# Optimization experiments

Hardware: AMD Instinct MI355X
Metric: run time of the kernel (lower is better)

Reference implementation:

```python
"""Hybrid decoder block: parallel gated differential-attention and gated-linear-attention branches.

Inputs: x (BATCH, SEQ, D_MODEL) float32 plus learned parameters (per-layer tensors stacked on a
leading DEPTH axis). Sixteen learned meta tokens are prepended (positions 0..15), the layer stack
runs over SEQ+16 positions causally, a final RMSNorm is applied and the meta positions are dropped.
Output: (BATCH, SEQ, D_MODEL).
"""
import math
import jax, jax.numpy as jnp
from jax import lax
import numpy as np

D_MODEL = 1024
BATCH = 4
SEQ = 4096
DEPTH = 1

N_META = 16
ROPE_THETA = 500000.0
NORM_EPS = 1e-5

DA_HEADS = 8
DA_HEAD_DIM = 64
DA_V_DIM = 2 * DA_HEAD_DIM
DA_QK_WIDTH = DA_HEADS * 2 * DA_HEAD_DIM
DA_WIDTH = DA_HEADS * DA_V_DIM
DA_ROT_DIM = DA_HEAD_DIM // 4
Q_BLOCK = 128

GLA_HEADS = 4
GLA_KEY_DIM = D_MODEL // 2
GLA_VAL_DIM = D_MODEL
GLA_DK = GLA_KEY_DIM // GLA_HEADS
GLA_DV = GLA_VAL_DIM // GLA_HEADS
GLA_GATE_RANK = 16
GLA_GATE_NORMALIZER = 16.0
GLA_CHUNK = 64

IN_SPLITS = (DA_QK_WIDTH, DA_QK_WIDTH, DA_WIDTH, DA_WIDTH,
             GLA_KEY_DIM, GLA_KEY_DIM, GLA_VAL_DIM, GLA_VAL_DIM,
             GLA_GATE_RANK,
             D_MODEL, D_MODEL)
W_IN_COLS = 4 * 1024 + 512 + 512 + 1024 + 1024 + 16 + 2 * 1024


def rms_norm(x, w, eps=NORM_EPS):
    xf = x.astype(jnp.float32)
    y = xf * lax.rsqrt(jnp.mean(xf * xf, axis=-1, keepdims=True) + eps)
    return (y * w.astype(jnp.float32)).astype(x.dtype)


def partial_rope(x, pos):
    half = DA_ROT_DIM // 2
    inv_freq = ROPE_THETA ** (-jnp.arange(half, dtype=jnp.float32) / half)
    ang = pos.astype(jnp.float32)[:, None] * inv_freq[None, :]
    cos, sin = jnp.cos(ang), jnp.sin(ang)
    xr = x[..., :DA_ROT_DIM].astype(jnp.float32)
    x1, x2 = xr[..., :half], xr[..., half:]
    rot = jnp.concatenate([x1 * cos - x2 * sin, x2 * cos + x1 * sin], axis=-1).astype(x.dtype)
    return jnp.concatenate([rot, x[..., DA_ROT_DIM:]], axis=-1)


def diff_attn_block(q1, q2, q_pos, k1, k2, v, k_pos, lam):
    scale = DA_HEAD_DIM ** -0.5
    mask = k_pos[None, :] <= q_pos[:, None]

    def probs(q, k):
        s = jnp.einsum("bhqd,bhkd->bhqk", q, k).astype(jnp.float32) * scale
        return jax.nn.softmax(jnp.where(mask, s, -jnp.inf), axis=-1)

    p = probs(q1, k1) - lam * probs(q2, k2)
    return jnp.einsum("bhqk,bhkv->bhqv", p.astype(v.dtype), v)


def diff_attention(q1, q2, k1, k2, v, pos, lam):
    B, H, L, d = q1.shape
    S = L - N_META
    nb = S // Q_BLOCK
    o_meta = diff_attn_block(q1[:, :, :N_META], q2[:, :, :N_META], pos[:N_META],
                             k1[:, :, :N_META], k2[:, :, :N_META], v[:, :, :N_META],
                             pos[:N_META], lam)

    def blocks(t):
        return t[:, :, N_META:].reshape(B, H, nb, Q_BLOCK, t.shape[-1]).transpose(2, 0, 1, 3, 4)

    pos_b = pos[N_META:].reshape(nb, Q_BLOCK)
    o_real = lax.map(lambda a: diff_attn_block(a[0], a[1], a[2], k1, k2, v, pos, lam),
                     (blocks(q1), blocks(q2), pos_b))
    o_real = o_real.transpose(1, 2, 0, 3, 4).reshape(B, H, S, v.shape[-1])
    return jnp.concatenate([o_meta, o_real], axis=2)


def gla_chunk(state, q, k, v, lg):
    f32 = jnp.float32
    C = q.shape[2]
    qf = q.astype(f32) * (GLA_DK ** -0.5)
    kf, vf = k.astype(f32), v.astype(f32)
    b = jnp.cumsum(lg.astype(f32), axis=2)
    causal = jnp.tril(jnp.ones((C, C), dtype=bool))[None, None, :, :, None]
    decay = jnp.exp(jnp.where(causal, b[:, :, :, None, :] - b[:, :, None, :, :], -jnp.inf))
    a = jnp.einsum("bhtc,bhjc,bhtjc->bhtj", qf, kf, decay)
    o = (jnp.einsum("bhtj,bhjv->bhtv", a, vf)
         + jnp.einsum("bhtc,bhcv->bhtv", qf * jnp.exp(b), state))
    b_last = b[:, :, -1]
    new_state = (jnp.exp(b_last)[..., None] * state
                 + jnp.einsum("bhjc,bhjv->bhcv", kf * jnp.exp(b_last[:, :, None, :] - b), vf))
    return new_state, o.astype(v.dtype)


def gla(q, k, v, lg):
    B, H, L, _ = q.shape
    S = L - N_META
    nc = S // GLA_CHUNK
    s0 = jnp.zeros((B, H, GLA_DK, GLA_DV), jnp.float32)
    s1, o_meta = gla_chunk(s0, q[:, :, :N_META], k[:, :, :N_META], v[:, :, :N_META], lg[:, :, :N_META])

    def chunks(t):
        return t[:, :, N_META:].reshape(B, H, nc, GLA_CHUNK, t.shape[-1]).transpose(2, 0, 1, 3, 4)

    _, o_real = lax.scan(lambda st, xs: gla_chunk(st, *xs), s1,
                         (chunks(q), chunks(k), chunks(v), chunks(lg)))
    o_real = o_real.transpose(1, 2, 0, 3, 4).reshape(B, H, S, GLA_DV)
    return jnp.concatenate([o_meta, o_real], axis=2)


def hybrid_layer(h, pos, lam_init, norm_w, w_in, lam_q1, lam_k1, lam_q2, lam_k2, da_subln_w,
                 gla_gate_w2, gla_gate_b, gla_norm_w, w_branch_a, w_branch_b, w_out):
    B, L, _ = h.shape
    u = rms_norm(h, norm_w)
    proj = u @ w_in
    (a_q, a_k, a_v, a_z, g_q, g_k, g_v, g_z, g_lr, gate_a, gate_b) = jnp.split(
        proj, list(np.cumsum(IN_SPLITS)[:-1]), axis=-1)

    qa = a_q.reshape(B, L, DA_HEADS, 2, DA_HEAD_DIM).transpose(3, 0, 2, 1, 4)
    ka = a_k.reshape(B, L, DA_HEADS, 2, DA_HEAD_DIM).transpose(3, 0, 2, 1, 4)
    va = a_v.reshape(B, L, DA_HEADS, DA_V_DIM).transpose(0, 2, 1, 3)
    q1, q2 = partial_rope(qa[0], pos), partial_rope(qa[1], pos)
    k1, k2 = partial_rope(ka[0], pos), partial_rope(ka[1], pos)
    lam = (jnp.exp(jnp.sum(lam_q1.astype(jnp.float32) * lam_k1.astype(jnp.float32)))
           - jnp.exp(jnp.sum(lam_q2.astype(jnp.float32) * lam_k2.astype(jnp.float32)))
           + lam_init)
    o_a = diff_attention(q1, q2, k1, k2, va, pos, lam)
    o_a = rms_norm(o_a, da_subln_w) * (1.0 - lam_init)
    o_a = o_a.transpose(0, 2, 1, 3).reshape(B, L, DA_WIDTH) * jax.nn.silu(a_z)
    y_a = o_a @ w_branch_a

    qb = g_q.reshape(B, L, GLA_HEADS, GLA_DK).transpose(0, 2, 1, 3)
    kb = g_k.reshape(B, L, GLA_HEADS, GLA_DK).transpose(0, 2, 1, 3)
    vb = g_v.reshape(B, L, GLA_HEADS, GLA_DV).transpose(0, 2, 1, 3)
    gk = (g_lr @ gla_gate_w2 + gla_gate_b).astype(jnp.float32)
    lg = (jax.nn.log_sigmoid(gk) / GLA_GATE_NORMALIZER).reshape(B, L, GLA_HEADS, GLA_DK).transpose(0, 2, 1, 3)
    o_b = rms_norm(gla(qb, kb, vb, lg), gla_norm_w)
    o_b = o_b.transpose(0, 2, 1, 3).reshape(B, L, GLA_VAL_DIM) * jax.nn.silu(g_z)
    y_b = o_b @ w_branch_b

    merged = jax.nn.sigmoid(gate_a) * y_a + jax.nn.sigmoid(gate_b) * y_b
    return h + merged @ w_out


def setup_inputs(seed: int = 0) -> dict:
    key = jax.random.key(seed)
    ks = jax.random.split(key, 17)
    f32 = jnp.float32
    n = lambda k, shape, s: jax.random.normal(k, shape, f32) * s
    return {
        "x": n(ks[0], (BATCH, SEQ, D_MODEL), 1.0),
        "meta_tokens": n(ks[1], (N_META, D_MODEL), 1.0),
        "norm_w": 1.0 + n(ks[2], (DEPTH, D_MODEL), 0.02),
        "w_in": n(ks[3], (DEPTH, D_MODEL, W_IN_COLS), D_MODEL ** -0.5),
        "lam_q1": n(ks[4], (DEPTH, DA_HEAD_DIM), 0.1),
        "lam_k1": n(ks[5], (DEPTH, DA_HEAD_DIM), 0.1),
        "lam_q2": n(ks[6], (DEPTH, DA_HEAD_DIM), 0.1),
        "lam_k2": n(ks[7], (DEPTH, DA_HEAD_DIM), 0.1),
        "da_subln_w": 1.0 + n(ks[8], (DEPTH, DA_V_DIM), 0.02),
        "gla_gate_w2": n(ks[9], (DEPTH, GLA_GATE_RANK, GLA_KEY_DIM), GLA_GATE_RANK ** -0.5),
        "gla_gate_b": n(ks[10], (DEPTH, GLA_KEY_DIM), 0.01),
        "gla_norm_w": 1.0 + n(ks[11], (DEPTH, GLA_DV), 0.02),
        "w_branch_a": n(ks[12], (DEPTH, DA_WIDTH, D_MODEL), DA_WIDTH ** -0.5),
        "w_branch_b": n(ks[13], (DEPTH, GLA_VAL_DIM, D_MODEL), GLA_VAL_DIM ** -0.5),
        "w_out": n(ks[14], (DEPTH, D_MODEL, D_MODEL), D_MODEL ** -0.5),
        "final_norm_w": 1.0 + n(ks[15], (D_MODEL,), 0.02),
    }


def reference(x, meta_tokens, norm_w, w_in, lam_q1, lam_k1, lam_q2, lam_k2, da_subln_w,
              gla_gate_w2, gla_gate_b, gla_norm_w, w_branch_a, w_branch_b, w_out, final_norm_w):
    B, S, D = x.shape
    meta = jnp.broadcast_to(meta_tokens.astype(x.dtype)[None], (B, N_META, D))
    h = jnp.concatenate([meta, x], axis=1)
    pos = jnp.arange(N_META + S, dtype=jnp.int32)
    for layer in range(DEPTH):
        lam_init = 0.8 - 0.6 * math.exp(-0.3 * layer)
        h = hybrid_layer(h, pos, lam_init, norm_w[layer], w_in[layer], lam_q1[layer], lam_k1[layer],
                         lam_q2[layer], lam_k2[layer], da_subln_w[layer], gla_gate_w2[layer],
                         gla_gate_b[layer], gla_norm_w[layer], w_branch_a[layer], w_branch_b[layer],
                         w_out[layer])
    return rms_norm(h, final_norm_w)[:, N_META:]
```

## Files before the change

kernel.hip:

```cpp
#include <hip/hip_runtime.h>
#include <hip/hip_cooperative_groups.h>
#include <cstdio>
#include <cstdint>
namespace cg = cooperative_groups;

#ifndef MULTI_LAUNCH
#define MULTI_LAUNCH 0
#endif
#ifndef PROBE_REP
#define PROBE_REP 0
#endif

typedef unsigned short bf16_t;
typedef short bf16x8 __attribute__((ext_vector_type(8)));
typedef float f32x4 __attribute__((ext_vector_type(4)));
typedef float f32x2 __attribute__((ext_vector_type(2)));
typedef float f32x16 __attribute__((ext_vector_type(16)));
typedef unsigned u32x4 __attribute__((ext_vector_type(4)));
typedef unsigned u32x2 __attribute__((ext_vector_type(2)));
typedef __bf16 bfv2 __attribute__((ext_vector_type(2)));

#define DI __device__ __forceinline__
#define MFMA32(a, b, c) __builtin_amdgcn_mfma_f32_32x32x16_bf16((a), (b), (c), 0, 0, 0)
#define MFMA16(a, b, c) __builtin_amdgcn_mfma_f32_16x16x32_bf16((a), (b), (c), 0, 0, 0)
// ... 451 lines not shown
    const bf16_t* ap = xb + (row0 + l15) * 1024 + khalf * 512 + 8 * g;
    const bf16_t* bp = wt + (size_t)l15 * 1024 + khalf * 512 + 8 * g;
    f32x4 acc = (f32x4){0.f, 0.f, 0.f, 0.f};
#pragma unroll 4
    for (int ks = 0; ks < 16; ++ks) {
        const bf16x8 a = *(const bf16x8*)(ap + ks * 32), bb = *(const bf16x8*)(bp + ks * 32);
        acc = MFMA16(a, bb, acc);
    }
    f32x4* red = (f32x4*)lds;
    __syncthreads();
    if (khalf == 1) red[rtile * 64 + lane] = acc;
    __syncthreads();
    if (khalf == 0) {
        const f32x4 o = red[rtile * 64 + lane];
        const float* rstd = (const float*)(p.ws + OFF_RSTD);
        bf16_t* glr = (bf16_t*)(p.ws + OFF_GLR);
#pragma unroll
        for (int i = 0; i < 4; ++i) {
            const size_t row = row0 + 4 * g + i;
            glr[row * 16 + l15] = f2bf((acc[i] + o[i]) * rstd[row]);
        }
    }
    __syncthreads();
}

DI void p1_meta_job(const Params& p, unsigned char* lds, int job) {
    const int tid = opaque_tid(), lane = tid & 63, wave = tid >> 6, l15 = lane & 15, g = lane >> 4;
    int c0;
    if (job < 64) c0 = 1024 + job * 16;
    else if (job < 128) c0 = 2048 + (job - 64) * 16;
    else if (job < 160) c0 = 4608 + (job - 128) * 16;
    else if (job < 224) c0 = 5120 + (job - 160) * 16;
    else c0 = 9216;
    const bf16_t* xbm = (const bf16_t*)(p.ws + OFF_XBM);
    const bf16_t* wt = (const bf16_t*)(p.ws + OFF_WIN_T);
    const bf16_t* ap = xbm + (size_t)l15 * 1024 + wave * 128 + 8 * g;
    const bf16_t* bp = wt + (size_t)(c0 + l15) * 1024 + wave * 128 + 8 * g;
    f32x4 acc = (f32x4){0.f, 0.f, 0.f, 0.f};
#pragma unroll
    for (int ks = 0; ks < 4; ++ks) {
        const bf16x8 a = *(const bf16x8*)(ap + ks * 32), bb = *(const bf16x8*)(bp + ks * 32);
        acc = MFMA16(a, bb, acc);
    }
    f32x4* red = (f32x4*)lds;
    __syncthreads();
    red[wave * 64 + lane] = acc;
    __syncthreads();
    if (wave == 0) {
        f32x4 s = red[lane];
#pragma unroll
        for (int w = 1; w < 8; ++w) { const f32x4 t = red[w * 64 + lane]; s.x += t.x; s.y += t.y; s.z += t.z; s.w += t.w; }
        const float* rstd = (const float*)(p.ws + OFF_RSTD) + MROWS;
        const float* rope = (const float*)(p.ws + OFF_ROPE);
        unsigned char* ws = p.ws;
        const int col = c0 + l15;
#pragma unroll
        for (int i = 0; i < 4; ++i) {
            const int row = 4 * g + i;
            float v = s[i] * rstd[row];
            if (job < 64 && (c0 & 63) == 0) {
                const float other = __shfl_xor(v, 8);
                const float* cs = rope + ((size_t)row * 8 + (l15 & 7)) * 2;
                const float c = cs[0], sn = cs[1];
                v = (l15 < 8) ? (v * c - other * sn) : (v * c + other * sn);
            }
            const bf16_t val = f2bf(v);
            if (job < 64) ((bf16_t*)(ws + OFF_AKM))[(size_t)(48 + row) * 1024 + (col - 1024)] = val;
            else if (job < 128) { const int n = col - 2048; ((bf16_t*)(ws + OFF_AVTM))[(size_t)n * 64 + 48 + row] = val; }
            else if (job < 160) ((bf16_t*)(ws + OFF_GKM))[(size_t)row * 512 + (col - 4608)] = val;
            else if (job < 224) { const int n = col - 5120; ((bf16_t*)(ws + OFF_GVTM))[(size_t)n * 64 + 48 + row] = val; }
            else ((bf16_t*)(ws + OFF_GLRM))[row * 16 + l15] = val;
        }
    }
    __syncthreads();
}

DI void phase1(const Params& p, unsigned char* lds) {
    for (int j = blockIdx.x; j < 256; j += gridDim.x) p1_glr_job(p, lds, j);
    for (int j = blockIdx.x; j < 225; j += gridDim.x) p1_meta_job(p, lds, j);
    pg8::Gemm g; g.A = (const bf16_t*)(p.ws + OFF_XB); g.Bt = (const bf16_t*)(p.ws + OFF_WIN_T); g.M = MROWS; g.N = 9216; g.K = 1024;
    SchedP1 S; EpiInProj E; E.ws = p.ws; E.dout = (unsigned char*)p.out;
    pg8::gemm_phase<EpiInProj, SchedP1, true, true>((PG8_LAS unsigned char*)lds, g, S, E);
}

DI void phase15(const Params& p, unsigned char* lds) {
    const int tid = opaque_tid(), col = tid;
    float w2[16];
#pragma unroll
    for (int j = 0; j < 16; ++j) w2[j] = p.gate_w2[j * 512 + col];
    const float bias = p.gate_b[col];
    unsigned char* ws = p.ws;
    unsigned char* dout = (unsigned char*)p.out;
    for (int item = blockIdx.x; item < 257; item += gridDim.x) {
        const bool meta = item == 256;
        const int b = item >> 6, c = item & 63;
        const size_t row0 = (size_t)b * 4096 + c * 64;
        const bf16_t* glr = meta ? (const bf16_t*)(ws + OFF_GLRM) : (const bf16_t*)(ws + OFF_GLR) + row0 * 16;
        const int nrows = meta ? 16 : 64;
        bf16_t* qp = (bf16_t*)(dout + DO_GQ) + row0 * 512 + col;
        const bf16_t* kin = meta ? (const bf16_t*)(ws + OFF_GKM) + col : (const bf16_t*)(dout + DO_GK) + row0 * 512 + col;
        bf16_t* kout = meta ? (bf16_t*)(ws + OFF_KTM) + 48 * 512 + col : (bf16_t*)(dout + DO_GK) + row0 * 512 + col;
        bf16_t* ktt = meta ? (bf16_t*)(ws + OFF_KTTM) + (size_t)col * 64 + 48 : (bf16_t*)(ws + OFF_WIN_T) + ((size_t)b * 512 + col) * 4096 + c * 64;
        __syncthreads();
        if (tid < nrows * 2) ((u32x4*)lds)[tid] = ((const u32x4*)glr)[tid];
        __syncthreads();
        float bsum = 0.f;
        bf16_t kc[8], qc[8], kn[8], qn[8];
#pragma unroll
        for (int rr = 0; rr < 8; ++rr) { kc[rr] = kin[(size_t)rr * 512]; qc[rr] = meta ? (bf16_t)0 : qp[(size_t)rr * 512]; }
        for (int r0 = 0; r0 < nrows; r0 += 8) {
            if (r0 + 8 < nrows) {
#pragma unroll
                for (int rr = 0; rr < 8; ++rr) { kn[rr] = kin[(size_t)(r0 + 8 + rr) * 512]; qn[rr] = meta ? (bf16_t)0 : qp[(size_t)(r0 + 8 + rr) * 512]; }
            }
            float kt8[8];
#pragma unroll
            for (int rr = 0; rr < 8; ++rr) {
                const int r = r0 + rr;
                const u32x4* g4 = (const u32x4*)(lds + r * 32);
                const u32x4 ga = g4[0], gb = g4[1];
                float gk = bias;
                gk += bflo(ga.x) * w2[0] + bfhi(ga.x) * w2[1] + bflo(ga.y) * w2[2] + bfhi(ga.y) * w2[3];
                gk += bflo(ga.z) * w2[4] + bfhi(ga.z) * w2[5] + bflo(ga.w) * w2[6] + bfhi(ga.w) * w2[7];
                gk += bflo(gb.x) * w2[8] + bfhi(gb.x) * w2[9] + bflo(gb.y) * w2[10] + bfhi(gb.y) * w2[11];
                gk += bflo(gb.z) * w2[12] + bfhi(gb.z) * w2[13] + bflo(gb.w) * w2[14] + bfhi(gb.w) * w2[15];
                const float lg = (fminf(gk, 0.f) - __logf(1.0f + __expf(-fabsf(gk)))) * (1.0f / 16.0f);
                bsum += lg;
                const float eb = __expf(bsum);
                const float kt = bf2f(kc[rr]) * __builtin_amdgcn_rcpf(eb);
                kt8[rr] = kt;
                kout[(size_t)r * 512] = f2bf(kt);
                if (!meta) qp[(size_t)r * 512] = f2bf(bf2f(qc[rr]) * 0.08838834764831845f * eb);
            }
            u32x4 o; o.x = pk2(kt8[0], kt8[1]); o.y = pk2(kt8[2], kt8[3]); o.z = pk2(kt8[4], kt8[5]); o.w = pk2(kt8[6], kt8[7]);
            *(u32x4*)(ktt + r0) = o;
#pragma unroll
            for (int rr = 0; rr < 8; ++rr) { kc[rr] = kn[rr]; qc[rr] = qn[rr]; }
        }
        if (meta) {
            ((float*)(ws + OFF_DECM))[col] = expf(bsum);
            bf16_t* km = (bf16_t*)(ws + OFF_KTM);
            for (int r = 0; r < 48; ++r) km[r * 512 + col] = 0;
            u32x4 z = {0u, 0u, 0u, 0u};
            u32x4* kz = (u32x4*)((bf16_t*)(ws + OFF_KTTM) + (size_t)col * 64);
#pragma unroll
            for (int j = 0; j < 6; ++j) kz[j] = z;
        } else {
            ((float*)(ws + OFF_DEC))[((size_t)b * 64 + c) * 512 + col] = expf(bsum);
        }
    }
}

constexpr int A_KROWB = 272, A_VROWB = 144, A_KB = 64 * A_KROWB, A_VB = 128 * A_VROWB, A_STAGE = A_KB + A_VB;
DI void attn_tile(const unsigned char* sK, const unsigned char* sV, int tt, int qb, int qs, int sub, int l31, int h,
                  const bf16x8 (&qf)[4], f32x16 (&O)[4], float& m, float& l) {
    const float SC = 0.125f * 1.4426950408889634f;
    f32x16 st[2];
#pragma unroll
    for (int k2 = 0; k2 < 2; ++k2)
#pragma unroll
        for (int i = 0; i < 16; ++i) st[k2][i] = 0.f;
#pragma unroll
    for (int k2 = 0; k2 < 2; ++k2)
#pragma unroll
        for (int ks = 0; ks < 4; ++ks) {
            const bf16x8 kf = *(const bf16x8*)(sK + (k2 * 32 + l31) * A_KROWB + (sub * 64 + ks * 16 + 8 * h) * 2);
            st[k2] = MFMA32(kf, qf[ks], st[k2]);
        }
    if (tt == 0) {
#pragma unroll
        for (int i = 0; i < 16; ++i) { st[0][i] = -INFINITY; if (i < 8) st[1][i] = -INFINITY; }
    } else if (tt >= 2 * qb + 1) {
        const int kbase = (tt - 1) * 64 + 4 * h;
#pragma unroll
        for (int k2 = 0; k2 < 2; ++k2)
#pragma unroll
            for (int i = 0; i < 16; ++i) {
                const int key = kbase + k2 * 32 + (i & 3) + 8 * (i >> 2);
                if (key > qs) st[k2][i] = -INFINITY;
            }
    }
    float mx = -INFINITY;
#pragma unroll
    for (int k2 = 0; k2 < 2; ++k2)
#pragma unroll
        for (int i = 0; i < 16; ++i) mx = fmaxf(mx, st[k2][i]);
    mx = fmaxf(mx, __shfl_xor(mx, 32));
    const float mnew = fmaxf(m, mx);
    const float alpha = __builtin_amdgcn_exp2f((m - mnew) * SC);
    const float mc = mnew * SC;
    m = mnew;
    float ps = 0.f;
#pragma unroll
    for (int k2 = 0; k2 < 2; ++k2)
#pragma unroll
        for (int i = 0; i < 16; ++i) { const float pv = __builtin_amdgcn_exp2f(st[k2][i] * SC - mc); st[k2][i] = pv; ps += pv; }
    l = l * alpha + ps;
#pragma unroll
    for (int d = 0; d < 4; ++d)
#pragma unroll
        for (int i = 0; i < 16; ++i) O[d][i] *= alpha;
    bf16x8 pb[4];
#pragma unroll
    for (int k4 = 0; k4 < 4; ++k4) {
        const int k2 = k4 >> 1, o8 = 8 * (k4 & 1);
        u32x4 pk;
        pk.x = pk2(st[k2][o8 + 0], st[k2][o8 + 1]); pk.y = pk2(st[k2][o8 + 2], st[k2][o8 + 3]);
        pk.z = pk2(st[k2][o8 + 4], st[k2][o8 + 5]); pk.w = pk2(st[k2][o8 + 6], st[k2][o8 + 7]);
        pb[k4] = __builtin_bit_cast(bf16x8, pk);
    }
#pragma unroll
    for (int d = 0; d < 4; ++d)
#pragma unroll
        for (int k4 = 0; k4 < 4; ++k4) {
            const bf16x8 vv = *(const bf16x8*)(sV + (d * 32 + l31) * A_VROWB + k4 * 32 + 16 * h);
            O[d] = MFMA32(vv, pb[k4], O[d]);
        }
}

DI void attn_item(const Params& p, unsigned char* lds, int b, int hd, int qb) {
    const int tid = opaque_tid(), lane = tid & 63, wave = tid >> 6, l31 = lane & 31, h = lane >> 5;
    const int sub = wave >> 2, rt = wave & 3;
    const bf16_t* aq = (const bf16_t*)((unsigned char*)p.out + DO_AQ);
    const bf16_t* ak = (const bf16_t*)(p.ws + OFF_AK);
    const bf16_t* avT = (const bf16_t*)(p.ws + OFF_AVT);
    const bf16_t* akm = (const bf16_t*)(p.ws + OFF_AKM);
    const bf16_t* avTm = (const bf16_t*)(p.ws + OFF_AVTM);
    bf16_t* az = (bf16_t*)(p.ws + OFF_AZ);
    const int qs = qb * 128 + rt * 32 + l31;
    const size_t grow = (size_t)b * 4096 + qs;
    bf16x8 qf[4];
#pragma unroll
    for (int ks = 0; ks < 4; ++ks) qf[ks] = *(const bf16x8*)(aq + grow * 1024 + hd * 128 + sub * 64 + ks * 16 + 8 * h);
    f32x16 O[4];
#pragma unroll
    for (int d = 0; d < 4; ++d)
#pragma unroll
        for (int i = 0; i < 16; ++i) O[d][i] = 0.f;
    float m = -INFINITY, l = 0.f;
    const int T = 2 * qb + 3;
    u32x4 k0r[2], v0r[2];
    const int krow_ = tid >> 4, kc_ = tid & 15, vdv_ = tid >> 3, vc_ = tid & 7;
    const bf16_t* kp = ak + ((size_t)b * 4096 + krow_) * 1024 + hd * 128 + kc_ * 8;
    const bf16_t* vp_ = avT + ((size_t)(b * 8 + hd) * 128 + vdv_) * 4096 + vc_ * 8;
#define A_LOAD_REAL(KR, VR)                                                                                                   \
    {                                                                                                                         \
        KR[0] = *(const u32x4*)kp; KR[1] = *(const u32x4*)(kp + 32 * 1024); kp += 64 * 1024;                                  \
        VR[0] = *(const u32x4*)vp_; VR[1] = *(const u32x4*)(vp_ + (size_t)64 * 4096); vp_ += 64;                              \
    }
#define A_STORE(KR, VR, buf_)                                                                                                 \
    {                                                                                                                         \
        unsigned char* sK_ = lds + (buf_) * A_STAGE; unsigned char* sV_ = sK_ + A_KB;                                         \
        _Pragma("unroll") for (int i = 0; i < 2; ++i) { const int pi = tid + 512 * i, row = pi >> 4, c = pi & 15;              \
            *(u32x4*)(sK_ + row * A_KROWB + c * 16) = KR[i]; }                                                                \
        _Pragma("unroll") for (int i = 0; i < 2; ++i) { const int pi = tid + 512 * i, dv = pi >> 3, c = pi & 7;                \
            unsigned char* d_ = sV_ + dv * A_VROWB + (c >> 1) * 32 + 8 * (c & 1); u32x2 a_, b_; a_.x = VR[i].x; a_.y = VR[i].y; b_.x = VR[i].z; b_.y = VR[i].w; \
            *(u32x2*)d_ = a_; *(u32x2*)(d_ + 16) = b_; }                                                                      \
    }
    {
        const bf16_t* km_ = akm + (size_t)krow_ * 1024 + hd * 128 + kc_ * 8;
        k0r[0] = *(const u32x4*)km_; k0r[1] = *(const u32x4*)(km_ + 32 * 1024);
        const bf16_t* vm_ = avTm + (size_t)(hd * 128 + vdv_) * 64 + vc_ * 8;
        v0r[0] = *(const u32x4*)vm_; v0r[1] = *(const u32x4*)(vm_ + 64 * 64);
    }
    A_STORE(k0r, v0r, 0);
    __syncthreads();
    for (int tt = 0; tt < T; ++tt) {
        if (tt + 1 < T) A_LOAD_REAL(k0r, v0r);
        attn_tile(lds + (tt & 1) * A_STAGE, lds + (tt & 1) * A_STAGE + A_KB, tt, qb, qs, sub, l31, h, qf, O, m, l);
        if (tt + 1 < T) A_STORE(k0r, v0r, (tt + 1) & 1);
        __syncthreads();
    }
#undef A_LOAD_REAL
#undef A_STORE
    float lam;
    {
        const float a_ = wave_sum(p.lq1[lane] * p.lk1[lane]);
        const float b_ = wave_sum(p.lq2[lane] * p.lk2[lane]);
        lam = expf(a_) - expf(b_) + 0.2f;
    }
    const float ltot = l + __shfl_xor(l, 32);
    const float linv = 1.0f / ltot;
    float* ex = (float*)lds;
    if (sub == 1) {
#pragma unroll
        for (int d = 0; d < 4; ++d)
#pragma unroll
            for (int i = 0; i < 16; ++i) { ex[(rt * 32 + l31) * 129 + d * 32 + (i & 3) + 8 * (i >> 2) + 4 * h] = O[d][i] * linv; if (i == 15) __builtin_amdgcn_sched_barrier(0); }
    }
    __syncthreads();
    if (sub == 0) {
        float ss = 0.f;
#pragma unroll
        for (int d = 0; d < 4; ++d)
#pragma unroll
            for (int i = 0; i < 16; ++i) {
                const float o2 = ex[(rt * 32 + l31) * 129 + d * 32 + (i & 3) + 8 * (i >> 2) + 4 * h];
                const float o = O[d][i] * linv - lam * o2;
                O[d][i] = o; ss += o * o;
                if (i == 15) __builtin_amdgcn_sched_barrier(0);
            }
        ss += __shfl_xor(ss, 32);
        const float rstd = 1.0f / sqrtf(ss * (1.0f / 128.0f) + EPS);
#pragma unroll
        for (int d = 0; d < 4; ++d)
#pragma unroll
            for (int g = 0; g < 4; ++g) {
                bf16_t* zp = az + grow * 1024 + hd * 128 + d * 32 + 8 * g + 4 * h;
                const u32x2 zz = *(const u32x2*)zp;
                u32x2 o;
                o.x = pk2(O[d][4 * g] * rstd * siluf_(bflo(zz.x)), O[d][4 * g + 1] * rstd * siluf_(bfhi(zz.x)));
                o.y = pk2(O[d][4 * g + 2] * rstd * siluf_(bflo(zz.y)), O[d][4 * g + 3] * rstd * siluf_(bfhi(zz.y)));
                *(u32x2*)zp = o;
                if (g == 3) __builtin_amdgcn_sched_barrier(0);
            }
    }
    __syncthreads();
}

constexpr int L_KROWB = 272, L_VROWB = 144, L_SROWB = 272;
constexpr int GLA_DL = 4;
#define L_BAR() { asm volatile("s_waitcnt lgkmcnt(0)" ::: "memory"); __builtin_amdgcn_s_barrier(); asm volatile("" ::: "memory"); }
template <int DL>
DI void gla_item(const Params& p, unsigned char* lds, int b, int hh, int sl) {
    constexpr int SLW = 32 * DL, NVP = SLW / 64;
    constexpr int L_K = 0, L_V = 64 * L_KROWB, L_S = L_V + SLW * L_VROWB;
    const int tid = opaque_tid(), lane = tid & 63, wave = tid >> 6, l15 = lane & 15, g = lane >> 4;
    const int tt = wave & 3, dvt = wave >> 2;
    unsigned char* ws = p.ws;
    unsigned char* dout = (unsigned char*)p.out;
    const bf16_t* gq = (const bf16_t*)(dout + DO_GQ);
    const bf16_t* gk = (const bf16_t*)(dout + DO_GK);
    const bf16_t* gvT = (const bf16_t*)(ws + OFF_GVT);
    const bf16_t* ktt = (const bf16_t*)(ws + OFF_WIN_T);
    const float* dec = (const float*)(ws + OFF_DEC);
    bf16_t* gz = (bf16_t*)(ws + OFF_GZ);
    float* ssqb = (float*)(ws + OFF_SSQB);
    unsigned char* sK = lds + L_K; unsigned char* sV = lds + L_V; unsigned char* sS = lds + L_S;
    for (int i = tid; i < SLW * L_SROWB / 4; i += 512) ((unsigned*)sS)[i] = 0u;
    f32x4 sacc[DL][2];
#pragma unroll
    for (int dl = 0; dl < DL; ++dl)
#pragma unroll
        for (int c = 0; c < 2; ++c) sacc[dl][c] = (f32x4){0.f, 0.f, 0.f, 0.f};
    u32x4 nk[2]; u32x4 nv[NVP]; bf16x8 nq[4]; bf16x8 nkt[2][2]; float nd[2]; u32x2 ngz[DL];
    const int cc0 = 16 * (2 * tt) + l15;
    const int dv0 = 16 * (dvt * DL);
    const int krow_ = tid >> 4, kc_ = tid & 15, vdv_ = tid >> 3, vc_ = tid & 7;
    const bf16_t* kp = gk + ((size_t)b * 4096 + krow_) * 512 + hh * 128 + kc_ * 8;
    const bf16_t* vp_ = gvT + ((size_t)(b * 4 + hh) * 256 + sl * SLW + vdv_) * 4096 + vc_ * 8;
    const bf16_t* ktp = ktt + ((size_t)(b * 4 + hh) * 128 + cc0) * 4096 + 8 * g;
    const float* dp = dec + (size_t)b * 64 * 512 + hh * 128 + cc0;
    const bf16_t* qp = gq + ((size_t)b * 4096 + 16 * tt + l15) * 512 + hh * 128 + 8 * g;
    bf16_t* gzp = gz + ((size_t)b * 4096 + 16 * tt + l15) * 1024 + hh * 256 + sl * SLW + dv0 + 4 * g;
#define L_LOAD_META()                                                                                                         \
    {                                                                                                                         \
        const bf16_t* km_ = (const bf16_t*)(ws + OFF_KTM) + (size_t)krow_ * 512 + hh * 128 + kc_ * 8;                         \
        nk[0] = *(const u32x4*)km_; nk[1] = *(const u32x4*)(km_ + 32 * 512);                                                  \
        _Pragma("unroll") for (int i = 0; i < NVP; ++i)                                                                       \
            nv[i] = *(const u32x4*)((const bf16_t*)(ws + OFF_GVTM) + (size_t)(hh * 256 + sl * SLW + vdv_ + 64 * i) * 64 + vc_ * 8); \
        _Pragma("unroll") for (int ct = 0; ct < 2; ++ct) _Pragma("unroll") for (int ks = 0; ks < 2; ++ks)                     \
            nkt[ct][ks] = *(const bf16x8*)((const bf16_t*)(ws + OFF_KTTM) + (size_t)(hh * 128 + cc0 + 16 * ct) * 64 + 32 * ks + 8 * g); \
        _Pragma("unroll") for (int ct = 0; ct < 2; ++ct) nd[ct] = ((const float*)(ws + OFF_DECM))[hh * 128 + cc0 + 16 * ct];  \
        _Pragma("unroll") for (int ks = 0; ks < 4; ++ks) nq[ks] = (bf16x8){0, 0, 0, 0, 0, 0, 0, 0};                           \
        _Pragma("unroll") for (int dl = 0; dl < DL; ++dl) ngz[dl] = (u32x2){0u, 0u};                                          \
    }
#define L_LOAD_REAL()                                                                                                         \
    {                                                                                                                         \
        nk[0] = *(const u32x4*)kp; nk[1] = *(const u32x4*)(kp + 32 * 512); kp += 64 * 512;                                    \
        _Pragma("unroll") for (int i = 0; i < NVP; ++i) nv[i] = *(const u32x4*)(vp_ + (size_t)(64 * i) * 4096);               \
        vp_ += 64;                                                                                                            \
        _Pragma("unroll") for (int ct = 0; ct < 2; ++ct) _Pragma("unroll") for (int ks = 0; ks < 2; ++ks)                     \
            nkt[ct][ks] = *(const bf16x8*)(ktp + (size_t)(16 * ct) * 4096 + 32 * ks);                                         \
        ktp += 64;                                                                                                            \
        nd[0] = dp[0]; nd[1] = dp[16]; dp += 512;                                                                             \
        _Pragma("unroll") for (int ks = 0; ks < 4; ++ks) nq[ks] = *(const bf16x8*)(qp + 32 * ks);                             \
        qp += 64 * 512;                                                                                                       \
        _Pragma("unroll") for (int dl = 0; dl < DL; ++dl) ngz[dl] = *(const u32x2*)(gzp + 16 * dl);                           \
        gzp += 64 * 1024;                                                                                                     \
    }
#define L_STORE()                                                                                                             \
    {                                                                                                                         \
        _Pragma("unroll") for (int i = 0; i < 2; ++i) { const int pi = tid + 512 * i, row = pi >> 4, c = pi & 15;              \
            *(u32x4*)(sK + row * L_KROWB + c * 16) = nk[i]; }                                                                 \
        _Pragma("unroll") for (int i = 0; i < NVP; ++i) *(u32x4*)(sV + (vdv_ + 64 * i) * L_VROWB + vc_ * 16) = nv[i];          \
    }
    L_LOAD_META();
    L_STORE();
    for (int n = 0; n <= 64; ++n) {
        bf16x8 cq[4], ckt[2][2]; float cd[2]; u32x2 cgz[DL];
#pragma unroll
        for (int ks = 0; ks < 4; ++ks) cq[ks] = nq[ks];
#pragma unroll
        for (int ct = 0; ct < 2; ++ct) { cd[ct] = nd[ct]; ckt[ct][0] = nkt[ct][0]; ckt[ct][1] = nkt[ct][1]; }
#pragma unroll
        for (int dl = 0; dl < DL; ++dl) cgz[dl] = ngz[dl];
        L_BAR();
        if (n + 1 <= 64) L_LOAD_REAL();
        if (n > 0) {
            f32x4 at[4];
#pragma unroll
            for (int jt = 0; jt < 4; ++jt) at[jt] = (f32x4){0.f, 0.f, 0.f, 0.f};
#pragma unroll
            for (int jt = 0; jt < 4; ++jt)
#pragma unroll
                for (int ks = 0; ks < 4; ++ks) {
                    const bf16x8 kf = *(const bf16x8*)(sK + (jt * 16 + l15) * L_KROWB + (ks * 32 + 8 * g) * 2);
                    at[jt] = MFMA16(kf, cq[ks], at[jt]);
                }
            const int tl = 16 * tt + l15;
#pragma unroll
            for (int jt = 0; jt < 4; ++jt)
#pragma unroll
                for (int i = 0; i < 4; ++i) if (16 * jt + 4 * g + i > tl) at[jt][i] = 0.f;
            bf16x8 pa[2];
#pragma unroll
            for (int s2 = 0; s2 < 2; ++s2) {
                u32x4 t;
                t.x = pk2(at[2 * s2][0], at[2 * s2][1]); t.y = pk2(at[2 * s2][2], at[2 * s2][3]);
                t.z = pk2(at[2 * s2 + 1][0], at[2 * s2 + 1][1]); t.w = pk2(at[2 * s2 + 1][2], at[2 * s2 + 1][3]);
                pa[s2] = __builtin_bit_cast(bf16x8, t);
            }
            const size_t row = (size_t)b * 4096 + (n - 1) * 64 + 16 * tt + l15;
#pragma unroll
            for (int dl = 0; dl < DL; ++dl) {
                const int dvr = dv0 + 16 * dl + l15;
                f32x4 o = (f32x4){0.f, 0.f, 0.f, 0.f};
#pragma unroll
                for (int s2 = 0; s2 < 2; ++s2) {
                    const unsigned char* vp = sV + dvr * L_VROWB + (32 * s2 + 4 * g) * 2;
                    const u32x2 lo = *(const u32x2*)vp, hi = *(const u32x2*)(vp + 32);
                    u32x4 vv; vv.x = lo.x; vv.y = lo.y; vv.z = hi.x; vv.w = hi.y;
                    o = MFMA16(__builtin_bit_cast(bf16x8, vv), pa[s2], o);
                }
#pragma unroll
                for (int ks = 0; ks < 4; ++ks) {
                    const bf16x8 sf = *(const bf16x8*)(sS + dvr * L_SROWB + (ks * 32 + 8 * g) * 2);
                    o = MFMA16(sf, cq[ks], o);
                }
                float ss = (o[0] * o[0] + o[1] * o[1]) + (o[2] * o[2] + o[3] * o[3]);
                ss += __shfl_xor(ss, 16); ss += __shfl_xor(ss, 32);
                u32x2 ov;
                ov.x = pk2(o[0] * siluf_(bflo(cgz[dl].x)), o[1] * siluf_(bfhi(cgz[dl].x)));
                ov.y = pk2(o[2] * siluf_(bflo(cgz[dl].y)), o[3] * siluf_(bfhi(cgz[dl].y)));
                *(u32x2*)(gz + row * 1024 + hh * 256 + sl * SLW + dv0 + 16 * dl + 4 * g) = ov;
                if (g == 0) ssqb[(row * 4 + hh) * 16 + sl * 2 * DL + dvt * DL + dl] = ss;
            }
        }
#pragma unroll
        for (int dl = 0; dl < DL; ++dl) {
#pragma unroll
            for (int ks = 0; ks < 2; ++ks) {
                const bf16x8 vf = *(const bf16x8*)(sV + (dv0 + 16 * dl + l15) * L_VROWB + (32 * ks + 8 * g) * 2);
                sacc[dl][0] = MFMA16(vf, ckt[0][ks], sacc[dl][0]);
                sacc[dl][1] = MFMA16(vf, ckt[1][ks], sacc[dl][1]);
            }
#pragma unroll
            for (int ct = 0; ct < 2; ++ct)
#pragma unroll
                for (int i = 0; i < 4; ++i) sacc[dl][ct][i] *= cd[ct];
        }
        L_BAR();
#pragma unroll
        for (int dl = 0; dl < DL; ++dl)
#pragma unroll
            for (int ct = 0; ct < 2; ++ct)
#pragma unroll
                for (int i = 0; i < 4; ++i)
                    *(bf16_t*)(sS + (dv0 + 16 * dl + 4 * g + i) * L_SROWB + (cc0 + 16 * ct) * 2) = f2bf(sacc[dl][ct][i]);
        if (n + 1 <= 64) L_STORE();
    }
#undef L_LOAD_META
#undef L_LOAD_REAL
#undef L_STORE
    __syncthreads();
}

DI void phase2(const Params& p, unsigned char* lds) {
    const int tid = opaque_tid();
    volatile unsigned* sItem = (volatile unsigned*)(lds + LDS_ITEM);
    constexpr unsigned NSL = 8 / GLA_DL, N_GLA = 2 * NSL, N_ATT = 128;
    if (tid == 0) sItem[1] = 0u;
    for (;;) {
        if (tid == 0) {
            unsigned* heads = (unsigned*)(p.ws + OFF_CTR);
            const unsigned x0 = (unsigned)__builtin_amdgcn_s_getreg((3 << 11) | 20) & 7u;
            unsigned k = sItem[1], it = 0xffffffffu;
            while (k < 8u) {
                const unsigned x = (x0 + k) & 7u;
                const unsigned got = atomicAdd(heads + x, 1u);
                if (got < N_GLA + N_ATT) { it = got | (x << 16); break; }
                ++k;
            }
            sItem[1] = k; sItem[0] = it;
        }
        __syncthreads();
        const unsigned item = (unsigned)__builtin_amdgcn_readfirstlane((int)sItem[0]);
        __syncthreads();
        if (item == 0xffffffffu) break;
        const unsigned x = item >> 16, idx = item & 0xffffu;
        if (idx < N_GLA) { const unsigned gi = x * N_GLA + idx; gla_item<GLA_DL>(p, lds, gi / (4 * NSL), (gi / NSL) & 3, gi % NSL); }
        else { const unsigned a = idx - N_GLA, pair = 4 * x + (a >> 5); attn_item(p, lds, pair & 3, pair >> 2, 31 - (int)(a & 31)); }
    }
}

DI void phase25(const Params& p, unsigned char* lds) {
    const int tid = opaque_tid(), lane = tid & 63, wave = tid >> 6;
    const float* ssqb = (const float*)(p.ws + OFF_SSQB);
    bf16_t* gz = (bf16_t*)(p.ws + OFF_GZ);
    for (int it = blockIdx.x; it < MROWS / 8; it += gridDim.x) {
        const size_t row = (size_t)it * 8 + wave;
        float s = ssqb[(row * 4 + (lane >> 4)) * 16 + (lane & 15)];
        s += __shfl_xor(s, 1); s += __shfl_xor(s, 2); s += __shfl_xor(s, 4); s += __shfl_xor(s, 8);
        const float r = 1.0f / sqrtf(s * (1.0f / 256.0f) + EPS);
        u32x4* ptr = (u32x4*)(gz + row * 1024 + lane * 16);
#pragma unroll
        for (int j = 0; j < 2; ++j) {
            u32x4 u = ptr[j], o;
            o.x = pk2(bflo(u.x) * r, bfhi(u.x) * r); o.y = pk2(bflo(u.y) * r, bfhi(u.y) * r);
            o.z = pk2(bflo(u.z) * r, bfhi(u.z) * r); o.w = pk2(bflo(u.w) * r, bfhi(u.w) * r);
            ptr[j] = o;
        }
    }
}

template <int PASS>
struct EpiMerge {
    static constexpr bool PERM = false, AFTER_DRAIN = false;
    unsigned char* ws;
    DI void operator()(const pg8::f32x4 (&acc)[2][2][4][2], const pg8::Unit& u, int wr, int wc, int fr, int fq) const {
        const unsigned char* sg = ws + (PASS == 0 ? OFF_SGB : OFF_SGA);
        bf16_t* merged = (bf16_t*)(ws + OFF_AK);
#pragma unroll
        for (int ai = 0; ai < 2; ++ai)
#pragma unroll
            for (int m = 0; m < 4; ++m) {
                const size_t tok = (size_t)u.pm * 256 + ai * 128 + wr * 64 + m * 16 + fr;
#pragma unroll
                for (int bj = 0; bj < 2; ++bj)
#pragma unroll
                    for (int n = 0; n < 2; ++n) {
                        const size_t off = tok * 1024 + u.pn * 256 + bj * 128 + wc * 32 + n * 16 + 4 * fq;
                        const unsigned ug = *(const unsigned*)(sg + off);
                        const float q = 1.0f / 255.0f;
                        float m0 = (float)(ug & 255u) * q * acc[ai][bj][m][n][0], m1 = (float)((ug >> 8) & 255u) * q * acc[ai][bj][m][n][1];
                        float m2 = (float)((ug >> 16) & 255u) * q * acc[ai][bj][m][n][2], m3 = (float)(ug >> 24) * q * acc[ai][bj][m][n][3];
                        if (PASS == 1) { const u32x2 t = *(const u32x2*)(merged + off); m0 += bflo(t.x); m1 += bfhi(t.x); m2 += bflo(t.y); m3 += bfhi(t.y); }
                        u32x2 o; o.x = pk2(m0, m1); o.y = pk2(m2, m3);
                        *(u32x2*)(merged + off) = o;
                    }
            }
    }
};
struct EpiOut {
    static constexpr bool PERM = false, AFTER_DRAIN = true;
    unsigned char* ws; const float* x; float* out; const float* fw;
    DI void fused(pg8::f32x4 (&acc)[2][2][4][2], const pg8::Unit& u, int wr, int wc, int fr, int fq, PG8_LAS unsigned char* lds, int wid, int lane) const {
        float* ssqh = (float*)(ws + OFF_SSQH);
        unsigned* pcnt = (unsigned*)(ws + OFF_XBAR + 14336) + u.pm;
#pragma unroll
        for (int ai = 0; ai < 2; ++ai)
#pragma unroll
            for (int m = 0; m < 4; ++m) {
                const size_t tok = (size_t)u.pm * 256 + ai * 128 + wr * 64 + m * 16 + fr;
                float ss = 0.f;
#pragma unroll
                for (int bj = 0; bj < 2; ++bj)
#pragma unroll
                    for (int n = 0; n < 2; ++n) {
                        const size_t off = tok * 1024 + u.pn * 256 + bj * 128 + wc * 32 + n * 16 + 4 * fq;
                        const f32x4 xv = *(const f32x4*)(x + off);
                        f32x4 o = acc[ai][bj][m][n];
                        o.x += xv.x; o.y += xv.y; o.z += xv.z; o.w += xv.w;
                        acc[ai][bj][m][n] = o;
                        ss += (o.x * o.x + o.y * o.y) + (o.z * o.z + o.w * o.w);
                    }
                ss += __shfl_xor(ss, 16); ss += __shfl_xor(ss, 32);
                if (fq == 0) ssqh[tok * 16 + u.pn * 4 + wc] = ss;
            }
        asm volatile("s_waitcnt vmcnt(0)" ::: "memory");
        __syncthreads();
        if (threadIdx.x == 0) {
            __builtin_amdgcn_fence(__ATOMIC_RELEASE, "agent");
            asm volatile("s_waitcnt vmcnt(0)" ::: "memory");
            __hip_atomic_fetch_add(pcnt, 1u, __ATOMIC_RELAXED, __HIP_MEMORY_SCOPE_AGENT);
            unsigned spins = 0u;
            while (__hip_atomic_load(pcnt, __ATOMIC_RELAXED, __HIP_MEMORY_SCOPE_AGENT) < 4u && ++spins < (1u << 22)) __builtin_amdgcn_s_sleep(1);
            __builtin_amdgcn_fence(__ATOMIC_ACQUIRE, "agent");
            asm volatile("s_waitcnt vmcnt(0)" ::: "memory");
        }
        __syncthreads();
#pragma unroll
        for (int ai = 0; ai < 2; ++ai)
#pragma unroll
            for (int m = 0; m < 4; ++m) {
                const size_t tok = (size_t)u.pm * 256 + ai * 128 + wr * 64 + m * 16 + fr;
                const f32x4* sp = (const f32x4*)(ssqh + tok * 16);
                const f32x4 a = sp[0], b2 = sp[1], c = sp[2], d = sp[3];
                const float s = ((a.x + a.y) + (a.z + a.w)) + ((b2.x + b2.y) + (b2.z + b2.w)) + ((c.x + c.y) + (c.z + c.w)) + ((d.x + d.y) + (d.z + d.w));
                const float rstd = 1.0f / sqrtf(s * (1.0f / 1024.0f) + EPS);
#pragma unroll
                for (int bj = 0; bj < 2; ++bj)
#pragma unroll
                    for (int n = 0; n < 2; ++n) {
                        const int col = u.pn * 256 + bj * 128 + wc * 32 + n * 16 + 4 * fq;
                        const f32x4 w = *(const f32x4*)(fw + col);
                        f32x4 o = acc[ai][bj][m][n];
                        o.x = o.x * rstd * w.x; o.y = o.y * rstd * w.y; o.z = o.z * rstd * w.z; o.w = o.w * rstd * w.w;
// ... 176 lines not shown
```

Before: 1.098 ms.

## Ping-pong attention waves over triple-buffered LDS with lazy softmax rescaling

The attention tile is split into a score/softmax phase and a PV phase. The two wave groups are staggered: one computes PV for the previous tile while the other computes scores, which needs a third LDS K/V stage. The online softmax now rescales O and l only when the running max grows by more than a threshold, so most tiles skip the rescale multiplies. LDS fragment loads in the attention and GLA inner loops are batched ahead of the MFMAs with sched_barriers, and the GLA output accumulation uses two chains to shorten MFMA dependency latency. The risks are higher LDS use from the extra stage, more register pressure, and rigid instruction scheduling.

```diff
diff --git a/kernel.hip b/kernel.hip
--- a/kernel.hip
+++ b/kernel.hip
@@ -627,21 +627,29 @@
 }
 
 constexpr int A_KROWB = 272, A_VROWB = 144, A_KB = 64 * A_KROWB, A_VB = 128 * A_VROWB, A_STAGE = A_KB + A_VB;
-DI void attn_tile(const unsigned char* sK, const unsigned char* sV, int tt, int qb, int qs, int sub, int l31, int h,
-                  const bf16x8 (&qf)[4], f32x16 (&O)[4], float& m, float& l) {
+DI void attn_s(const unsigned char* sK, int tt, int qb, int qs, int sub, int l31, int h,
+               const bf16x8 (&qf)[4], f32x16 (&O)[4], float& m, float& l, bf16x8 (&pb)[4]) {
     const float SC = 0.125f * 1.4426950408889634f;
     f32x16 st[2];
 #pragma unroll
     for (int k2 = 0; k2 < 2; ++k2)
 #pragma unroll
         for (int i = 0; i < 16; ++i) st[k2][i] = 0.f;
-#pragma unroll
-    for (int k2 = 0; k2 < 2; ++k2)
-#pragma unroll
-        for (int ks = 0; ks < 4; ++ks) {
-            const bf16x8 kf = *(const bf16x8*)(sK + (k2 * 32 + l31) * A_KROWB + (sub * 64 + ks * 16 + 8 * h) * 2);
-            st[k2] = MFMA32(kf, qf[ks], st[k2]);
-        }
+    {
+        const unsigned char* kb = sK + l31 * A_KROWB + (sub * 64 + 8 * h) * 2;
+        bf16x8 ka[4], kc[4];
+#pragma unroll
+        for (int i = 0; i < 4; ++i) ka[i] = *(const bf16x8*)(kb + (i & 1) * 32 * A_KROWB + (i >> 1) * 32);
+        __builtin_amdgcn_sched_barrier(0);
+#pragma unroll
+        for (int i = 0; i < 4; ++i) kc[i] = *(const bf16x8*)(kb + (i & 1) * 32 * A_KROWB + (2 + (i >> 1)) * 32);
+        __builtin_amdgcn_sched_barrier(0);
+#pragma unroll
+        for (int i = 0; i < 4; ++i) st[i & 1] = MFMA32(ka[i], qf[i >> 1], st[i & 1]);
+        __builtin_amdgcn_sched_barrier(0);
+#pragma unroll
+        for (int i = 0; i < 4; ++i) st[i & 1] = MFMA32(kc[i], qf[2 + (i >> 1)], st[i & 1]);
+    }
     if (tt == 0) {
 #pragma unroll
         for (int i = 0; i < 16; ++i) { st[0][i] = -INFINITY; if (i < 8) st[1][i] = -INFINITY; }
@@ -655,27 +663,33 @@
                 if (key > qs) st[k2][i] = -INFINITY;
             }
     }
-    float mx = -INFINITY;
-#pragma unroll
-    for (int k2 = 0; k2 < 2; ++k2)
-#pragma unroll
-        for (int i = 0; i < 16; ++i) mx = fmaxf(mx, st[k2][i]);
+    f32x16 mv;
+#pragma unroll
+    for (int i = 0; i < 16; ++i) mv[i] = fmaxf(st[0][i], st[1][i]);
+    float mx = fmaxf(fmaxf(fmaxf(fmaxf(mv[0], mv[1]), mv[2]), fmaxf(fmaxf(mv[3], mv[4]), mv[5])), fmaxf(fmaxf(mv[6], mv[7]), mv[8]));
+    mx = fmaxf(mx, fmaxf(fmaxf(fmaxf(mv[9], mv[10]), mv[11]), fmaxf(fmaxf(mv[12], mv[13]), mv[14])));
+    mx = fmaxf(mx, mv[15]);
     mx = fmaxf(mx, __shfl_xor(mx, 32));
-    const float mnew = fmaxf(m, mx);
-    const float alpha = __builtin_amdgcn_exp2f((m - mnew) * SC);
-    const float mc = mnew * SC;
-    m = mnew;
-    float ps = 0.f;
-#pragma unroll
-    for (int k2 = 0; k2 < 2; ++k2)
-#pragma unroll
-        for (int i = 0; i < 16; ++i) { const float pv = __builtin_amdgcn_exp2f(st[k2][i] * SC - mc); st[k2][i] = pv; ps += pv; }
-    l = l * alpha + ps;
-#pragma unroll
-    for (int d = 0; d < 4; ++d)
-#pragma unroll
-        for (int i = 0; i < 16; ++i) O[d][i] *= alpha;
-    bf16x8 pb[4];
+    const float mcand = fmaxf(m, mx);
+    if (__builtin_amdgcn_ballot_w64((mcand - m) * SC > 8.0f) != 0ull) {
+        const float alpha = __builtin_amdgcn_exp2f((m - mcand) * SC);
+        m = mcand;
+        l *= alpha;
+#pragma unroll
+        for (int d = 0; d < 4; ++d) O[d] = O[d] * alpha;
+    }
+    const float mc = m * SC;
+#pragma unroll
+    for (int k2 = 0; k2 < 2; ++k2) {
+        st[k2] = st[k2] * SC - mc;
+#pragma unroll
+        for (int i = 0; i < 16; ++i) st[k2][i] = __builtin_amdgcn_exp2f(st[k2][i]);
+    }
+    {
+        const f32x16 sv = st[0] + st[1];
+        const float ps = (((sv[0] + sv[1]) + (sv[2] + sv[3])) + ((sv[4] + sv[5]) + (sv[6] + sv[7]))) + (((sv[8] + sv[9]) + (sv[10] + sv[11])) + ((sv[12] + sv[13]) + (sv[14] + sv[15])));
+        l += ps;
+    }
 #pragma unroll
     for (int k4 = 0; k4 < 4; ++k4) {
         const int k2 = k4 >> 1, o8 = 8 * (k4 & 1);
@@ -684,13 +698,35 @@
         pk.z = pk2(st[k2][o8 + 4], st[k2][o8 + 5]); pk.w = pk2(st[k2][o8 + 6], st[k2][o8 + 7]);
         pb[k4] = __builtin_bit_cast(bf16x8, pk);
     }
-#pragma unroll
-    for (int d = 0; d < 4; ++d)
-#pragma unroll
-        for (int k4 = 0; k4 < 4; ++k4) {
-            const bf16x8 vv = *(const bf16x8*)(sV + (d * 32 + l31) * A_VROWB + k4 * 32 + 16 * h);
-            O[d] = MFMA32(vv, pb[k4], O[d]);
-        }
+}
+DI void attn_pv(const unsigned char* sV, int l31, int h, const bf16x8 (&pb)[4], f32x16 (&O)[4]) {
+    {
+        const unsigned char* vb = sV + l31 * A_VROWB + 16 * h;
+        bf16x8 va[4], vc[4];
+#pragma unroll
+        for (int d = 0; d < 4; ++d) va[d] = *(const bf16x8*)(vb + d * 32 * A_VROWB);
+        __builtin_amdgcn_sched_barrier(0);
+#pragma unroll
+        for (int d = 0; d < 4; ++d) vc[d] = *(const bf16x8*)(vb + d * 32 * A_VROWB + 32);
+        __builtin_amdgcn_sched_barrier(0);
+#pragma unroll
+        for (int d = 0; d < 4; ++d) O[d] = MFMA32(va[d], pb[0], O[d]);
+        __builtin_amdgcn_sched_barrier(0);
+#pragma unroll
+        for (int d = 0; d < 4; ++d) va[d] = *(const bf16x8*)(vb + d * 32 * A_VROWB + 64);
+        __builtin_amdgcn_sched_barrier(0);
+#pragma unroll
+        for (int d = 0; d < 4; ++d) O[d] = MFMA32(vc[d], pb[1], O[d]);
+        __builtin_amdgcn_sched_barrier(0);
+#pragma unroll
+        for (int d = 0; d < 4; ++d) vc[d] = *(const bf16x8*)(vb + d * 32 * A_VROWB + 96);
+        __builtin_amdgcn_sched_barrier(0);
+#pragma unroll
+        for (int d = 0; d < 4; ++d) O[d] = MFMA32(va[d], pb[2], O[d]);
+        __builtin_amdgcn_sched_barrier(0);
+#pragma unroll
+        for (int d = 0; d < 4; ++d) O[d] = MFMA32(vc[d], pb[3], O[d]);
+    }
 }
 
 DI void attn_item(const Params& p, unsigned char* lds, int b, int hd, int qb) {
@@ -740,12 +776,23 @@
     }
     A_STORE(k0r, v0r, 0);
     __syncthreads();
+    bf16x8 pb[4];
+    int bc = 0, bp = 2, bn = 1;
     for (int tt = 0; tt < T; ++tt) {
         if (tt + 1 < T) A_LOAD_REAL(k0r, v0r);
-        attn_tile(lds + (tt & 1) * A_STAGE, lds + (tt & 1) * A_STAGE + A_KB, tt, qb, qs, sub, l31, h, qf, O, m, l);
-        if (tt + 1 < T) A_STORE(k0r, v0r, (tt + 1) & 1);
+        if (sub == 0) {
+            attn_s(lds + bc * A_STAGE, tt, qb, qs, sub, l31, h, qf, O, m, l, pb);
+            attn_pv(lds + bc * A_STAGE + A_KB, l31, h, pb, O);
+        } else {
+            if (tt > 0) attn_pv(lds + bp * A_STAGE + A_KB, l31, h, pb, O);
+            attn_s(lds + bc * A_STAGE, tt, qb, qs, sub, l31, h, qf, O, m, l, pb);
+        }
+        if (tt + 1 < T) A_STORE(k0r, v0r, bn);
         __syncthreads();
-    }
+        bp = bc; bc = bn; bn = (bn == 2) ? 0 : bn + 1;
+    }
+    if (sub == 1) attn_pv(lds + bp * A_STAGE + A_KB, l31, h, pb, O);
+    __syncthreads();
 #undef A_LOAD_REAL
 #undef A_STORE
     float lam;
@@ -876,13 +923,21 @@
             f32x4 at[4];
 #pragma unroll
             for (int jt = 0; jt < 4; ++jt) at[jt] = (f32x4){0.f, 0.f, 0.f, 0.f};
-#pragma unroll
-            for (int jt = 0; jt < 4; ++jt)
-#pragma unroll
-                for (int ks = 0; ks < 4; ++ks) {
-                    const bf16x8 kf = *(const bf16x8*)(sK + (jt * 16 + l15) * L_KROWB + (ks * 32 + 8 * g) * 2);
-                    at[jt] = MFMA16(kf, cq[ks], at[jt]);
-                }
+            {
+                const unsigned char* kb = sK + l15 * L_KROWB + 16 * g;
+                bf16x8 ka[8], kc[8];
+#pragma unroll
+                for (int i = 0; i < 8; ++i) ka[i] = *(const bf16x8*)(kb + (i & 3) * 16 * L_KROWB + (i >> 2) * 64);
+                __builtin_amdgcn_sched_barrier(0);
+#pragma unroll
+                for (int i = 0; i < 8; ++i) kc[i] = *(const bf16x8*)(kb + (i & 3) * 16 * L_KROWB + (2 + (i >> 2)) * 64);
+                __builtin_amdgcn_sched_barrier(0);
+#pragma unroll
+                for (int i = 0; i < 8; ++i) at[i & 3] = MFMA16(ka[i], cq[i >> 2], at[i & 3]);
+                __builtin_amdgcn_sched_barrier(0);
+#pragma unroll
+                for (int i = 0; i < 8; ++i) at[i & 3] = MFMA16(kc[i], cq[2 + (i >> 2)], at[i & 3]);
+            }
             const int tl = 16 * tt + l15;
 #pragma unroll
             for (int jt = 0; jt < 4; ++jt)
@@ -901,17 +956,25 @@
             for (int dl = 0; dl < DL; ++dl) {
                 const int dvr = dv0 + 16 * dl + l15;
                 f32x4 o = (f32x4){0.f, 0.f, 0.f, 0.f};
-#pragma unroll
-                for (int s2 = 0; s2 < 2; ++s2) {
-                    const unsigned char* vp = sV + dvr * L_VROWB + (32 * s2 + 4 * g) * 2;
-                    const u32x2 lo = *(const u32x2*)vp, hi = *(const u32x2*)(vp + 32);
-                    u32x4 vv; vv.x = lo.x; vv.y = lo.y; vv.z = hi.x; vv.w = hi.y;
-                    o = MFMA16(__builtin_bit_cast(bf16x8, vv), pa[s2], o);
-                }
-#pragma unroll
-                for (int ks = 0; ks < 4; ++ks) {
-                    const bf16x8 sf = *(const bf16x8*)(sS + dvr * L_SROWB + (ks * 32 + 8 * g) * 2);
-                    o = MFMA16(sf, cq[ks], o);
+                {
+                    u32x4 vv[2]; bf16x8 sf[4];
+#pragma unroll
+                    for (int s2 = 0; s2 < 2; ++s2) {
+                        const unsigned char* vp = sV + dvr * L_VROWB + (32 * s2 + 4 * g) * 2;
+                        const u32x2 lo = *(const u32x2*)vp, hi = *(const u32x2*)(vp + 32);
+                        vv[s2].x = lo.x; vv[s2].y = lo.y; vv[s2].z = hi.x; vv[s2].w = hi.y;
+                    }
+#pragma unroll
+                    for (int ks = 0; ks < 4; ++ks) sf[ks] = *(const bf16x8*)(sS + dvr * L_SROWB + (ks * 32 + 8 * g) * 2);
+                    __builtin_amdgcn_sched_barrier(0);
+                    f32x4 o2 = (f32x4){0.f, 0.f, 0.f, 0.f};
+                    o = MFMA16(__builtin_bit_cast(bf16x8, vv[0]), pa[0], o);
+                    o2 = MFMA16(sf[0], cq[0], o2);
+                    o = MFMA16(__builtin_bit_cast(bf16x8, vv[1]), pa[1], o);
+                    o2 = MFMA16(sf[1], cq[1], o2);
+                    o = MFMA16(sf[2], cq[2], o);
+                    o2 = MFMA16(sf[3], cq[3], o2);
+                    o = o + o2;
                 }
                 float ss = (o[0] * o[0] + o[1] * o[1]) + (o[2] * o[2] + o[3] * o[3]);
                 ss += __shfl_xor(ss, 16); ss += __shfl_xor(ss, 32);
@@ -922,13 +985,18 @@
                 if (g == 0) ssqb[(row * 4 + hh) * 16 + sl * 2 * DL + dvt * DL + dl] = ss;
             }
         }
+        bf16x8 vfs[DL][2];
+#pragma unroll
+        for (int dl = 0; dl < DL; ++dl)
+#pragma unroll
+            for (int ks = 0; ks < 2; ++ks) vfs[dl][ks] = *(const bf16x8*)(sV + (dv0 + 16 * dl + l15) * L_VROWB + (32 * ks + 8 * g) * 2);
+        __builtin_amdgcn_sched_barrier(0);
 #pragma unroll
         for (int dl = 0; dl < DL; ++dl) {
 #pragma unroll
             for (int ks = 0; ks < 2; ++ks) {
-                const bf16x8 vf = *(const bf16x8*)(sV + (dv0 + 16 * dl + l15) * L_VROWB + (32 * ks + 8 * g) * 2);
-                sacc[dl][0] = MFMA16(vf, ckt[0][ks], sacc[dl][0]);
-                sacc[dl][1] = MFMA16(vf, ckt[1][ks], sacc[dl][1]);
+                sacc[dl][0] = MFMA16(vfs[dl][ks], ckt[0][ks], sacc[dl][0]);
+                sacc[dl][1] = MFMA16(vfs[dl][ks], ckt[1][ks], sacc[dl][1]);
             }
 #pragma unroll
             for (int ct = 0; ct < 2; ++ct)
```

After: 1.049 ms. -4.4%, faster.
